# Kernel optimization log

Measured on AMD Instinct MI355X. Metric: run time of the kernel, lower is better.

Reference implementation:

```python
import jax, jax.numpy as jnp
from jax import lax
import numpy as np

D_MODEL = 1024
BATCH = 8
SEQ = 2048
DEPTH = 1
DEC_BATCH = 128
DEC_SEQ = 1

MIX_WIDTH = 2 * D_MODEL
CONV_CH = MIX_WIDTH // 2
CONV_GROUPS = 16
SHORT_CONV_W = 3
SSM_CH = MIX_WIDTH - CONV_CH
SSM_HEAD_DIM = 64
SSM_HEADS = SSM_CH // SSM_HEAD_DIM
SSM_GROUPS = 2
SSM_STATE = 128
SSM_CONV_W = 4
SSM_CHUNK = 128
XBC_CH = SSM_CH + 2 * SSM_GROUPS * SSM_STATE
IN_COLS = 3 * CONV_CH + SSM_CH + XBC_CH + SSM_HEADS
D_FF = 4 * D_MODEL
ALPHA = (2 * DEPTH) ** 0.25
BETA = (8 * DEPTH) ** -0.25
LN_EPS = 1e-5
RMS_EPS = 1e-5


def layer_norm(x, g, b):
    xf = x.astype(jnp.float32)
    mu = jnp.mean(xf, axis=-1, keepdims=True)
    var = jnp.mean(jnp.square(xf - mu), axis=-1, keepdims=True)
    y = (xf - mu) * lax.rsqrt(var + LN_EPS) * g.astype(jnp.float32) + b.astype(jnp.float32)
    return y.astype(x.dtype)


def group_rms_norm(x, w, n_groups):
    shape = x.shape
    xf = x.astype(jnp.float32).reshape(*shape[:-1], n_groups, shape[-1] // n_groups)
    xf = xf * lax.rsqrt(jnp.mean(jnp.square(xf), axis=-1, keepdims=True) + RMS_EPS)
    return (xf.reshape(shape) * w.astype(jnp.float32)).astype(x.dtype)


def causal_dwconv(inp, buf, w):
    k_w = w.shape[0]
    l_ = inp.shape[1]
    full = jnp.concatenate([buf.astype(inp.dtype), inp], axis=1)
    out = sum(full[:, k:k + l_] * w[k] for k in range(k_w))
    return out, full[:, l_:]


def ssd_chunked(xh, dt, a, bm, cm, s0):
    b_, l_, h_, p_ = xh.shape
    g_, n_ = bm.shape[2], bm.shape[3]
    e_ = h_ // g_
    cl = min(SSM_CHUNK, l_)
    nc = -(-l_ // cl)
    pad = nc * cl - l_
    padf = lambda t: jnp.pad(t, [(0, 0), (0, pad)] + [(0, 0)] * (t.ndim - 2))
    xdt = padf(xh.astype(jnp.float32) * dt[..., None]).reshape(b_, nc, cl, g_, e_, p_)
    dta = padf(dt * a).reshape(b_, nc, cl, g_, e_).transpose(0, 1, 3, 4, 2)
    bm = padf(bm.astype(jnp.float32)).reshape(b_, nc, cl, g_, n_)
    cm = padf(cm.astype(jnp.float32)).reshape(b_, nc, cl, g_, n_)
    acs = jnp.cumsum(dta, axis=-1)
    causal = jnp.tril(jnp.ones((cl, cl), dtype=bool))
    seg = acs[..., :, None] - acs[..., None, :]
    lmat = jnp.exp(jnp.where(causal, seg, -jnp.inf))
    cb = jnp.einsum('bcsgn,bctgn->bcgst', cm, bm)
    y_diag = jnp.einsum('bcgest,bctgep->bcsgep', cb[:, :, :, None] * lmat, xdt)
    decay_out = jnp.exp(acs[..., -1:] - acs)
    chunk_states = jnp.einsum('bcsgn,bcsgep->bcgepn', bm, xdt * decay_out.transpose(0, 1, 4, 2, 3)[..., None])
    chunk_decay = jnp.exp(acs[..., -1])

    def step(carry, inp):
        st, dec = inp
        return carry * dec[..., None, None] + st, carry

    s0g = s0.astype(jnp.float32).reshape(b_, g_, e_, p_, n_)
    s_final, s_prev = lax.scan(step, s0g, (jnp.moveaxis(chunk_states, 1, 0), jnp.moveaxis(chunk_decay, 1, 0)))
    s_prev = jnp.moveaxis(s_prev, 0, 1)
    c_dec = cm[:, :, :, :, None, :] * jnp.exp(acs).transpose(0, 1, 4, 2, 3)[..., None]
    y_off = jnp.einsum('bcsgen,bcgepn->bcsgep', c_dec, s_prev)
    y = (y_diag + y_off).reshape(b_, nc * cl, h_, p_)[:, :l_]
    return y, s_final.reshape(b_, h_, p_, n_)


def mixer(u, conv_buf, ssm_conv_buf, ssm_state, w_in, conv_w, conv_norm_w, ssm_conv_w, ssm_conv_b,
          dt_bias, a_log, d_skip, ssm_norm_w, w_out):
    b_, l_ = u.shape[0], u.shape[1]
    proj = jnp.einsum('bld,dk->blk', u, w_in)
    cuts = [CONV_CH, 2 * CONV_CH, 3 * CONV_CH, 3 * CONV_CH + SSM_CH, 3 * CONV_CH + SSM_CH + XBC_CH]
    gb, gc, hv, z, xbc, dt_raw = jnp.split(proj, cuts, axis=-1)
    cv, new_conv_buf = causal_dwconv(gc * hv, conv_buf, conv_w)
    y_conv = group_rms_norm(gb * cv, conv_norm_w, CONV_GROUPS)
    xbc_c, new_ssm_conv_buf = causal_dwconv(xbc, ssm_conv_buf, ssm_conv_w)
    xbc_c = jax.nn.silu(xbc_c + ssm_conv_b)
    xs, bm, cm = jnp.split(xbc_c, [SSM_CH, SSM_CH + SSM_GROUPS * SSM_STATE], axis=-1)
    xh = xs.reshape(b_, l_, SSM_HEADS, SSM_HEAD_DIM)
    bm = bm.reshape(b_, l_, SSM_GROUPS, SSM_STATE)
    cm = cm.reshape(b_, l_, SSM_GROUPS, SSM_STATE)
    dt = jax.nn.softplus(dt_raw.astype(jnp.float32) + dt_bias.astype(jnp.float32))
    a = -jnp.exp(a_log.astype(jnp.float32))
    y, new_state = ssd_chunked(xh, dt, a, bm, cm, ssm_state)
    y = y + xh.astype(jnp.float32) * d_skip.astype(jnp.float32)[:, None]
    y = y.reshape(b_, l_, SSM_CH) * jax.nn.silu(z.astype(jnp.float32))
    y_ssm = group_rms_norm(y, ssm_norm_w, SSM_GROUPS).astype(u.dtype)
    out = jnp.einsum('blk,kd->bld', jnp.concatenate([y_conv, y_ssm], axis=-1), w_out)
    return out, new_conv_buf, new_ssm_conv_buf, new_state.astype(ssm_state.dtype)


def decoder_layer(x, c, conv_buf, ssm_conv_buf, ssm_state, w_ada, b_ada, w_in, conv_w, conv_norm_w,
                  ssm_conv_w, ssm_conv_b, dt_bias, a_log, d_skip, ssm_norm_w, w_out,
                  ln1_g, ln1_b, w_up, w_down, ln2_g, ln2_b):
    mod = (c @ w_ada + b_ada)[:, None, :]
    sh1, sc1, g1, sh2, sc2, g2 = jnp.split(mod, 6, axis=-1)
    u = x * (1 + sc1) + sh1
    m, new_conv, new_ssm_conv, new_ssm = mixer(u, conv_buf, ssm_conv_buf, ssm_state, w_in, conv_w, conv_norm_w,
                                               ssm_conv_w, ssm_conv_b, dt_bias, a_log, d_skip, ssm_norm_w, w_out)
    x = layer_norm(ALPHA * x + (1 + g1) * m, ln1_g, ln1_b)
    v = x * (1 + sc2) + sh2
    hid = jnp.square(jax.nn.relu(jnp.einsum('bld,df->blf', v, w_up)))
    x = layer_norm(ALPHA * x + (1 + g2) * jnp.einsum('blf,fd->bld', hid, w_down), ln2_g, ln2_b)
    return x, new_conv, new_ssm_conv, new_ssm


def setup_inputs(seed: int = 0) -> dict:
    key = jax.random.key(seed)
    ks = jax.random.split(key, 32)
    f32 = jnp.float32
    nrm = lambda k, shape, s: jax.random.normal(k, shape, f32) * s
    dt0 = jnp.exp(jax.random.uniform(ks[20], (DEPTH, SSM_HEADS), f32, np.log(1e-3), np.log(1e-1)))
    return {
        'x_prompt': nrm(ks[0], (BATCH, SEQ, D_MODEL), 1.0),
        'x_sample': nrm(ks[1], (DEC_BATCH, DEC_SEQ, D_MODEL), 1.0),
        'state_conv': nrm(ks[2], (DEPTH, DEC_BATCH, SHORT_CONV_W - 1, CONV_CH), 1.0),
        'state_ssm_conv': nrm(ks[3], (DEPTH, DEC_BATCH, SSM_CONV_W - 1, XBC_CH), 1.0),
        'state_ssm': nrm(ks[4], (DEPTH, DEC_BATCH, SSM_HEADS, SSM_HEAD_DIM, SSM_STATE), 0.1),
        'c_prompt': nrm(ks[5], (BATCH, D_MODEL), 1.0),
        'c_sample': nrm(ks[6], (DEC_BATCH, D_MODEL), 1.0),
        'w_ada': nrm(ks[7], (DEPTH, D_MODEL, 6 * D_MODEL), 0.1 * D_MODEL ** -0.5),
        'b_ada': nrm(ks[8], (DEPTH, 6 * D_MODEL), 0.01),
        'w_in': nrm(ks[9], (DEPTH, D_MODEL, IN_COLS), D_MODEL ** -0.5),
        'conv_w': nrm(ks[10], (DEPTH, SHORT_CONV_W, CONV_CH), SHORT_CONV_W ** -0.5),
        'conv_norm_w': 1.0 + nrm(ks[11], (DEPTH, CONV_CH), 0.02),
        'ssm_conv_w': nrm(ks[12], (DEPTH, SSM_CONV_W, XBC_CH), SSM_CONV_W ** -0.5),
        'ssm_conv_b': nrm(ks[13], (DEPTH, XBC_CH), 0.01),
        'dt_bias': dt0 + jnp.log(-jnp.expm1(-dt0)),
        'a_log': jnp.log(jax.random.uniform(ks[14], (DEPTH, SSM_HEADS), f32, 1.0, 16.0)),
        'd_skip': 1.0 + nrm(ks[15], (DEPTH, SSM_HEADS), 0.02),
        'ssm_norm_w': 1.0 + nrm(ks[16], (DEPTH, SSM_CH), 0.02),
        'w_out': nrm(ks[17], (DEPTH, MIX_WIDTH, D_MODEL), BETA * MIX_WIDTH ** -0.5),
        'ln1_g': 1.0 + nrm(ks[18], (DEPTH, D_MODEL), 0.02),
        'ln1_b': nrm(ks[19], (DEPTH, D_MODEL), 0.01),
        'w_up': nrm(ks[21], (DEPTH, D_MODEL, D_FF), D_MODEL ** -0.5),
        'w_down': nrm(ks[22], (DEPTH, D_FF, D_MODEL), BETA * D_FF ** -0.5),
        'ln2_g': 1.0 + nrm(ks[23], (DEPTH, D_MODEL), 0.02),
        'ln2_b': nrm(ks[24], (DEPTH, D_MODEL), 0.01),
    }


def reference(x_prompt, x_sample, state_conv, state_ssm_conv, state_ssm, c_prompt, c_sample,
              w_ada, b_ada, w_in, conv_w, conv_norm_w, ssm_conv_w, ssm_conv_b, dt_bias, a_log, d_skip,
              ssm_norm_w, w_out, ln1_g, ln1_b, w_up, w_down, ln2_g, ln2_b):
    bp = x_prompt.shape[0]
    zero_conv = jnp.zeros((bp, SHORT_CONV_W - 1, CONV_CH), x_prompt.dtype)
    zero_ssm_conv = jnp.zeros((bp, SSM_CONV_W - 1, XBC_CH), x_prompt.dtype)
    zero_ssm = jnp.zeros((bp, SSM_HEADS, SSM_HEAD_DIM, SSM_STATE), state_ssm.dtype)
    hp, hs = x_prompt, x_sample
    p_conv, p_sconv, p_ssm, s_conv, s_sconv, s_ssm = [], [], [], [], [], []
    for i in range(DEPTH):
        lw = (w_ada[i], b_ada[i], w_in[i], conv_w[i], conv_norm_w[i], ssm_conv_w[i], ssm_conv_b[i],
              dt_bias[i], a_log[i], d_skip[i], ssm_norm_w[i], w_out[i], ln1_g[i], ln1_b[i],
              w_up[i], w_down[i], ln2_g[i], ln2_b[i])
        hp, pc, psc, pss = decoder_layer(hp, c_prompt, zero_conv, zero_ssm_conv, zero_ssm, *lw)
        hs, sc, ssc, sss = decoder_layer(hs, c_sample, state_conv[i], state_ssm_conv[i], state_ssm[i], *lw)
        p_conv.append(pc); p_sconv.append(psc); p_ssm.append(pss)
        s_conv.append(sc); s_sconv.append(ssc); s_ssm.append(sss)
    return (hp, hs, jnp.stack(p_conv), jnp.stack(p_sconv), jnp.stack(p_ssm),
            jnp.stack(s_conv), jnp.stack(s_sconv), jnp.stack(s_ssm))
```

## Files before the change

kernel.hip:

```cpp
#include <hip/hip_runtime.h>
#include <hip/hip_cooperative_groups.h>
#include <cstdio>
#include <cstdint>
namespace cg = cooperative_groups;
namespace pg8 {
#define PG8_LAS __attribute__((address_space(3)))
typedef unsigned short bf16_t;
typedef short bf16x8 __attribute__((ext_vector_type(8)));
typedef float f32x4 __attribute__((ext_vector_type(4)));
typedef unsigned u32x4 __attribute__((ext_vector_type(4)));
constexpr int BM = 256, BK = 64, HALF = 128, HTB = HALF * BK * 2  , STAGE_BYTES = 8 * HTB, NXCD = 8, WGM = 8;

__host__ __device__ __forceinline__ int lds_byte(int r, int c) { const int st = (r >> 4) * 2 + (c >> 5), rr = r & 15, cc = c & 31, ob = rr * 64 + cc * 2; return st * 1024 + (ob ^ (((ob >> 9) & 1) << 5)); }
__host__ __device__ __forceinline__ void stage_rc(int b, int& R, int& C) { const int st = b / 1024, sb = b % 1024, swz = sb ^ (((sb >> 9) & 1) << 5); R = (st >> 1) * 16 + swz / 64; C = (st & 1) * 32 + (swz % 64) / 2; }
__host__ __device__ __forceinline__ int perm32(int rho) { const int n = rho >> 4, i = rho & 15; return 8 * (i >> 2) + 4 * n + (i & 3); }

struct Unit { int pm, pn; };
struct Gemm { const bf16_t* A; const bf16_t* Bt; int M, N, K; };

struct StaticOrder {
    int nM, nN, nwg, G, c;
    __host__ __device__ void init(int M, int N, int G_, int c_) { nM = M / BM; nN = N / BM; nwg = nM * nN; G = G_; c = c_; }
    __host__ __device__ bool next(int i, Unit& u) const {
        const long L = (long)i * G + c; if (L >= nwg) return false;
// ... 179 lines not shown
#undef PG8_SA
#undef PG8_SB
#undef PG8_STAGE
#undef PG8_LDA
#undef PG8_LDB
#undef PG8_MMA
#undef PG8_WAIT_V
#undef PG8_WAIT_L
#undef PG8_BAR
#undef PG8_SCHED
}
}

#define LAS __attribute__((address_space(3)))
typedef unsigned short bf16_t;
typedef short bf16x8 __attribute__((ext_vector_type(8)));
typedef short bf16x4 __attribute__((ext_vector_type(4)));
typedef float f32x4 __attribute__((ext_vector_type(4)));
typedef unsigned u32x4 __attribute__((ext_vector_type(4)));
typedef unsigned u32x2 __attribute__((ext_vector_type(2)));

constexpr int DM = 1024, NP = 16384, NSMP = 128, NR = NP + NSMP, NINW = 5648, NINM = 5632, XBC = 1536, DFF = 4096, MIX = 2048;
constexpr float ALPHA = 1.189207115002721f, LN_EPS = 1e-5f, RMS_EPS = 1e-5f;
constexpr int NWAVES = 8, NTHREADS = 512;
constexpr int LDS_BYTES = 147456;
constexpr size_t O_Y = 0, O_NCP = 16908288, O_NSCP = 16924672, O_NSP = 16961536, O_NCS = 18010112, O_NSCS = 18272256, O_NSS = 18862080;
constexpr size_t MiB = 1u << 20;
constexpr size_t WS_WADA = 1 * MiB, WS_BT = 1 * MiB, WS_WIN = 13 * MiB, WS_WOUT = 24 * MiB, WS_WUP = 28 * MiB, WS_WDOWN = 36 * MiB;
constexpr size_t WS_CBF = 44 * MiB, WS_MOD = 45 * MiB, WS_DTRAW = 49 * MiB, WS_SXBC = 50 * MiB + 512 * 1024, WS_CDEC = 51 * MiB + 512 * 1024;
constexpr size_t WS_S0 = 52 * MiB, WS_S1 = 85 * MiB, WS_S2 = 118 * MiB, WS_S3 = 151 * MiB, WS_S4 = 200 * MiB, WS_S5 = 233 * MiB;

struct Args {
    const float* in[25]; float* out; unsigned char* ws; int ph_lo, ph_hi;
};
typedef const __attribute__((address_space(4))) Args* CArgs;
#define AP() ({ CArgs _p = (CArgs)__builtin_amdgcn_kernarg_segment_ptr(); asm volatile("" : "+s"(_p)); _p; })

__device__ __forceinline__ unsigned f2bf(float f) { unsigned u = __builtin_bit_cast(unsigned, f); return (u + 0x7fffu + ((u >> 16) & 1u)) >> 16; }
__device__ __forceinline__ unsigned pk2(float lo, float hi) { return pg8::cvt_pk_bf16(lo, hi); }
__device__ __forceinline__ float bflo(unsigned u) { return __builtin_bit_cast(float, u << 16); }
__device__ __forceinline__ float bfhi(unsigned u) { return __builtin_bit_cast(float, u & 0xffff0000u); }
__device__ __forceinline__ void unpack8(const u32x4 v, float* f) { f[0] = bflo(v.x); f[1] = bfhi(v.x); f[2] = bflo(v.y); f[3] = bfhi(v.y); f[4] = bflo(v.z); f[5] = bfhi(v.z); f[6] = bflo(v.w); f[7] = bfhi(v.w); }
__device__ __forceinline__ float wave_sum(float v) {
#pragma unroll
    for (int o = 1; o < 64; o <<= 1) v += __shfl_xor(v, o);
    return v;
}
__device__ __forceinline__ float siluf(float x) { return x / (1.0f + __expf(-x)); }
__device__ __forceinline__ float softplusf(float x) { return x > 20.f ? x : log1pf(__expf(x)); }
#define LDS_FENCE() asm volatile("s_waitcnt lgkmcnt(0)" ::: "memory")

__device__ __forceinline__ void transpose_item(const float* W, int ldw, int nblk, int K, bf16_t* WT, LAS float* scr, int item, int lane) {
    const int kb = item / nblk, nb = item % nblk, k0 = 64 * kb, n0 = 32 * nb;
#pragma unroll 8
    for (int i = 0; i < 32; ++i) { const int kk = 2 * i + (lane >> 5); scr[kk * 33 + (lane & 31)] = W[(size_t)(k0 + kk) * ldw + n0 + (lane & 31)]; }
    LDS_FENCE();
    const int c = lane & 7;
#pragma unroll
    for (int j = 0; j < 4; ++j) { const int n = (lane >> 3) + 8 * j; const LAS float* s = scr + (8 * c) * 33 + n;
        u32x4 o; o.x = pk2(s[0 * 33], s[1 * 33]); o.y = pk2(s[2 * 33], s[3 * 33]); o.z = pk2(s[4 * 33], s[5 * 33]); o.w = pk2(s[6 * 33], s[7 * 33]);
        *(u32x4*)(WT + (size_t)(n0 + n) * K + k0 + 8 * c) = o; }
    LDS_FENCE();
}

template <int KS, class Epi>
__device__ __forceinline__ void small_gemm(LAS float* red, const bf16_t* A, int lda, const bf16_t* Bt, int ldb, int Mtiles, int ntiles_total, int K, const Epi& epi, int it0, int itstride) {
    const int tid = threadIdx.x, wave = __builtin_amdgcn_readfirstlane(tid >> 6), lane = tid & 63, r16 = lane & 15, quad = lane >> 4;
    constexpr int TPW = 8 / KS;
    const int sub = wave / KS, ks = wave % KS, kchunk = K / KS;
    const int niter = (ntiles_total + TPW - 1) / TPW;
    for (int it = it0; it < niter; it += itstride) {
        const int tile = it * TPW + sub; const bool valid = tile < ntiles_total;
        f32x4 acc = {0.f, 0.f, 0.f, 0.f}; int mt = 0, nt = 0;
        if (valid) {
            mt = tile % Mtiles; nt = tile / Mtiles;
            const bf16_t* ap = A + (size_t)(mt * 16 + r16) * lda + ks * kchunk + quad * 8;
            const bf16_t* bp = Bt + (size_t)(nt * 16 + r16) * ldb + ks * kchunk + quad * 8;
            for (int k = 0; k < kchunk; k += 256) {
                bf16x8 a[8], b[8];
#pragma unroll
                for (int j = 0; j < 8; ++j) { a[j] = *(const bf16x8*)(ap + k + j * 32); b[j] = *(const bf16x8*)(bp + k + j * 32); }
#pragma unroll
                for (int j = 0; j < 8; ++j) acc = __builtin_amdgcn_mfma_f32_16x16x32_bf16(b[j], a[j], acc, 0, 0, 0);
            }
        }
        if constexpr (KS > 1) {
            *(LAS f32x4*)(red + (wave * 64 + lane) * 4) = acc;
            __syncthreads();
            if (ks == 0) {
#pragma unroll
                for (int q = 1; q < KS; ++q) acc += *(const LAS f32x4*)(red + ((wave + q) * 64 + lane) * 4);
            }
            __syncthreads();
        }
        if (valid && ks == 0) epi(mt * 16 + r16, nt * 16 + quad * 4, acc);
    }
}
struct EpiMod { float* mod; const float* b_ada;
    __device__ __forceinline__ void operator()(int row, int col, f32x4 v) const { if (row < 136) *(f32x4*)(mod + (size_t)row * 6144 + col) = v + *(const f32x4*)(b_ada + col); } };
struct EpiProjS { bf16_t *gb, *gc, *hv, *z, *xbc;
    __device__ __forceinline__ void operator()(int row, int col, f32x4 v) const {
        bf16_t* base; int ldc; int c = col;
        if (c < 1024) { base = gb; ldc = 1024; } else if (c < 2048) { base = gc; c -= 1024; ldc = 1024; } else if (c < 3072) { base = hv; c -= 2048; ldc = 1024; }
        else if (c < 4096) { base = z; c -= 3072; ldc = 1024; } else { base = xbc; c -= 4096; ldc = 1536; }
        u32x2 w; w.x = pk2(v[0], v[1]); w.y = pk2(v[2], v[3]); *(u32x2*)(base + (size_t)(NP + row) * ldc + c) = w; } };
struct EpiHidS { bf16_t* O;
    __device__ __forceinline__ void operator()(int row, int col, f32x4 v) const {
#pragma unroll
        for (int e = 0; e < 4; ++e) { const float a = fmaxf(v[e], 0.f); v[e] = a * a; }
        u32x2 w; w.x = pk2(v[0], v[1]); w.y = pk2(v[2], v[3]); *(u32x2*)(O + (size_t)(NP + row) * DFF + col) = w; } };
struct EpiResS { const float* base  ; float* out; const float* gate  ;
    __device__ __forceinline__ void operator()(int row, int col, f32x4 v) const {
        const f32x4 g = *(const f32x4*)(gate + (size_t)row * 6144 + col) + 1.0f; const f32x4 bs = *(const f32x4*)(base + (size_t)row * 1024 + col);
        *(f32x4*)(out + (size_t)row * 1024 + col) = bs * ALPHA + g * v; } };

__device__ __forceinline__ void dt_scan(const float* dtraw, int rowbase, int h, float dtb, float a, int lane, float& dt0, float& dt1, float& acs0, float& acs1, float& total) {
    const float r0 = dtraw[(size_t)(rowbase + 2 * lane) * 16 + h] + dtb, r1 = dtraw[(size_t)(rowbase + 2 * lane + 1) * 16 + h] + dtb;
    dt0 = softplusf(r0); dt1 = softplusf(r1);
    const float d0 = dt0 * a, d1 = dt1 * a;
    float incl = d0 + d1;
#pragma unroll
    for (int o = 1; o < 64; o <<= 1) { const float t = __shfl_up(incl, o); if (lane >= o) incl += t; }
    const float excl = incl - (d0 + d1);
    acs0 = excl + d0; acs1 = excl + d0 + d1;
    total = __shfl(incl, 63);
}

__device__ __forceinline__ void ln_row(const float* xrow, const float* g, const float* bta, int lane, f32x4 (&v)[4]) {
    const f32x4* xr = (const f32x4*)xrow + lane; float s = 0.f;
#pragma unroll
    for (int j = 0; j < 4; ++j) { v[j] = xr[64 * j]; s += (v[j].x + v[j].y) + (v[j].z + v[j].w); }
    const float mean = wave_sum(s) * (1.f / DM); float s2 = 0.f;
#pragma unroll
    for (int j = 0; j < 4; ++j) { v[j] = v[j] - mean; s2 += (v[j].x * v[j].x + v[j].y * v[j].y) + (v[j].z * v[j].z + v[j].w * v[j].w); }
    const float rstd = 1.f / sqrtf(wave_sum(s2) * (1.f / DM) + LN_EPS);
#pragma unroll
    for (int j = 0; j < 4; ++j) { const f32x4 gg = *((const f32x4*)g + lane + 64 * j), bb = *((const f32x4*)bta + lane + 64 * j); v[j] = v[j] * rstd * gg + bb; }
}

#define XB_TMO      128
#define XB_XCNT(j)  (256  + 64 * (j))
#define XB_XSUB(j)  (1280 + 64 * (j))
#define XB_XGEN(j)  (2304 + 64 * (j))
#define XB_TOP      3328
#define XB_TOPGEN   3392
#define XCD_BAR_WORDS 3456
#define XB_SPIN_CAP (1u << 18)

__device__ __forceinline__ unsigned xb_ld(unsigned* p)              { return __hip_atomic_load(p, __ATOMIC_RELAXED, __HIP_MEMORY_SCOPE_AGENT); }
__device__ __forceinline__ unsigned xb_add(unsigned* p, unsigned v) { return __hip_atomic_fetch_add(p, v, __ATOMIC_RELAXED, __HIP_MEMORY_SCOPE_AGENT); }
__device__ __forceinline__ unsigned xb_xcc_id() { return (unsigned)__builtin_amdgcn_s_getreg((3 << 11) | 20) & 0xFu; }
#define XB_SPIN(cond, bar) do { unsigned _sp = 0; while (cond) { __builtin_amdgcn_s_sleep(1); \
    if ((++_sp & 255u) == 0u) { if (xb_ld(&(bar)[XB_TMO])) break; if (_sp > XB_SPIN_CAP) { atomicAdd(&(bar)[XB_TMO], 1u); break; } } } } while (0)

struct XcdBarrier {
    unsigned* bar; unsigned x;
    volatile LAS unsigned* st;
};

__device__ __forceinline__ XcdBarrier xcd_barrier_post(unsigned* bar, volatile LAS unsigned* st) {
    XcdBarrier b; b.bar = bar; b.x = xb_xcc_id(); b.st = st;
    if (threadIdx.x == 0) (void)xb_add(&bar[XB_XCNT(b.x)], 1u);
    return b;
}
__device__ __forceinline__ void xcd_barrier_complete(unsigned* bar, unsigned x, unsigned& nloc, unsigned& nx) {
    const unsigned G = gridDim.x * gridDim.y * gridDim.z;
    unsigned sum, cnt, mine, sp = 0u;
    for (;;) {
        sum = 0u; cnt = 0u; mine = 0u;
#pragma unroll
        for (unsigned j = 0; j < 16; ++j) { const unsigned c = xb_ld(&bar[XB_XCNT(j)]); sum += c; cnt += (c > 0u) ? 1u : 0u; mine = (j == x) ? c : mine; }
        if (sum == G) break;
        __builtin_amdgcn_s_sleep(1);
        if ((++sp & 255u) == 0u) { if (xb_ld(&bar[XB_TMO])) break; if (sp > XB_SPIN_CAP) { atomicAdd(&bar[XB_TMO], 1u); break; } }
    }
    nloc = mine > 0u ? mine : 1u; nx = cnt > 0u ? cnt : 1u;
}

__device__ __forceinline__ void xcd_barrier(const XcdBarrier& b) {
    asm volatile("s_waitcnt vmcnt(0)" ::: "memory");
    __syncthreads();
    if (threadIdx.x == 0) {
        unsigned* bar = b.bar;
        __builtin_amdgcn_s_waitcnt(0);
// ... 139 lines not shown
                    for (int c4 = 0; c4 < 4; ++c4) { const f32x4 wv = wp[c4];
#pragma unroll
                        for (int q = 0; q < 4; ++q) acc[c4 * 4 + q] += u[e] * wv[q]; } }
            }
#pragma unroll
            for (int c = 0; c < 16; ++c) acc[c] = wave_sum(acc[c]);
            if (lane == 0) {
#pragma unroll
                for (int c4 = 0; c4 < 4; ++c4) *(f32x4*)(dtraw + (size_t)r * 16 + c4 * 4) = (f32x4){acc[c4 * 4], acc[c4 * 4 + 1], acc[c4 * 4 + 2], acc[c4 * 4 + 3]};
            }
        }
        __syncthreads();
    }
    SEAM(2);
    if (IN(3)) for (int rep_ = 0; rep_ < (((MK_DUPMASK >> 3) & 1) ? 2 : 1); ++rep_) { CArgs A_ = AP();
        pg8::Gemm g{ubf, WinT, NP, NINM, DM}; pg8::StaticOrder S; S.init(NP, NINM, G, bid);
        pg8::EpiProj E{gbB, gcB, hvB, zB, xbcB};
        pg8::gemm_phase<pg8::EpiProj, pg8::StaticOrder, true, true>(L, g, S, E);
        __syncthreads();
        EpiProjS ES{gbB, gcB, hvB, zB, xbcB};
        small_gemm<1>((LAS float*)L, ubf + (size_t)NP * DM, DM, WinT, DM, 8, 8 * 352, 1024, ES, (bid + 128) % G, G);
    }
    SEAM(3);
    if (IN(4)) for (int rep_ = 0; rep_ < (((MK_DUPMASK >> 4) & 1) ? 2 : 1); ++rep_) { CArgs A_ = AP();
        for (int T = gw; T < 2048 + 128; T += NGW) {
            const bool smp = T >= 2048; const int row0 = smp ? NP + (T - 2048) : T * 8, n = smp ? 1 : 8;
            const int b = row0 >> 11, t0 = row0 & 2047, c0 = 16 * lane;
            float cw[3][16], nw[16], p1[16], p2[16];
#pragma unroll
            for (int k = 0; k < 3; ++k)
#pragma unroll
                for (int q = 0; q < 4; ++q) { const f32x4 v = *(const f32x4*)(conv_w + k * 1024 + c0 + 4 * q); cw[k][4 * q] = v.x; cw[k][4 * q + 1] = v.y; cw[k][4 * q + 2] = v.z; cw[k][4 * q + 3] = v.w; }
#pragma unroll
            for (int q = 0; q < 4; ++q) { const f32x4 v = *(const f32x4*)(conv_norm_w + c0 + 4 * q); nw[4 * q] = v.x; nw[4 * q + 1] = v.y; nw[4 * q + 2] = v.z; nw[4 * q + 3] = v.w; }
            if (smp) {
                const float* st = state_conv + (size_t)(T - 2048) * 2048 + c0;
#pragma unroll
                for (int q = 0; q < 4; ++q) { const f32x4 a = *(const f32x4*)(st + 4 * q), bb = *(const f32x4*)(st + 1024 + 4 * q);
                    p2[4 * q] = a.x; p2[4 * q + 1] = a.y; p2[4 * q + 2] = a.z; p2[4 * q + 3] = a.w; p1[4 * q] = bb.x; p1[4 * q + 1] = bb.y; p1[4 * q + 2] = bb.z; p1[4 * q + 3] = bb.w; }
            } else if (t0 == 0) {
#pragma unroll
                for (int e = 0; e < 16; ++e) { p1[e] = 0.f; p2[e] = 0.f; }
            } else {
#pragma unroll
                for (int hh = 0; hh < 2; ++hh) {
                    float a[16], bb[16];
                    const size_t o2 = (size_t)(row0 - 2) * 1024 + c0 + 8 * hh, o1 = (size_t)(row0 - 1) * 1024 + c0 + 8 * hh;
                    unpack8(*(const u32x4*)(gcB + o2), a); unpack8(*(const u32x4*)(hvB + o2), a + 8);
                    unpack8(*(const u32x4*)(gcB + o1), bb); unpack8(*(const u32x4*)(hvB + o1), bb + 8);
#pragma unroll
                    for (int e = 0; e < 8; ++e) { p2[8 * hh + e] = a[e] * a[8 + e]; p1[8 * hh + e] = bb[e] * bb[8 + e]; }
                }
            }
            for (int i = 0; i < n; ++i) {
                const int row = row0 + i; float gv[16], cv[16], hv[16], ch[16], y[16];
                const size_t o = (size_t)row * 1024 + c0;
                unpack8(*(const u32x4*)(gbB + o), gv); unpack8(*(const u32x4*)(gbB + o + 8), gv + 8);
                unpack8(*(const u32x4*)(gcB + o), cv); unpack8(*(const u32x4*)(gcB + o + 8), cv + 8);
                unpack8(*(const u32x4*)(hvB + o), hv); unpack8(*(const u32x4*)(hvB + o + 8), hv + 8);
                float ss = 0.f;
#pragma unroll
                for (int e = 0; e < 16; ++e) { ch[e] = cv[e] * hv[e]; const float c3 = cw[0][e] * p2[e] + cw[1][e] * p1[e] + cw[2][e] * ch[e]; y[e] = gv[e] * c3; ss += y[e] * y[e]; }
                ss += __shfl_xor(ss, 1); ss += __shfl_xor(ss, 2);
                const float rstd = 1.0f / sqrtf(ss * (1.f / 64.f) + RMS_EPS);
                u32x4 w0, w1;
                w0.x = pk2(y[0] * rstd * nw[0], y[1] * rstd * nw[1]); w0.y = pk2(y[2] * rstd * nw[2], y[3] * rstd * nw[3]); w0.z = pk2(y[4] * rstd * nw[4], y[5] * rstd * nw[5]); w0.w = pk2(y[6] * rstd * nw[6], y[7] * rstd * nw[7]);
                w1.x = pk2(y[8] * rstd * nw[8], y[9] * rstd * nw[9]); w1.y = pk2(y[10] * rstd * nw[10], y[11] * rstd * nw[11]); w1.z = pk2(y[12] * rstd * nw[12], y[13] * rstd * nw[13]); w1.w = pk2(y[14] * rstd * nw[14], y[15] * rstd * nw[15]);
                *(u32x4*)(ymix + (size_t)row * MIX + c0) = w0; *(u32x4*)(ymix + (size_t)row * MIX + c0 + 8) = w1;
                if (smp) {
                    float* o0 = dout + O_NCS + (size_t)(T - 2048) * 2048 + c0;
#pragma unroll
                    for (int q = 0; q < 4; ++q) { *(f32x4*)(o0 + 4 * q) = (f32x4){p1[4 * q], p1[4 * q + 1], p1[4 * q + 2], p1[4 * q + 3]}; *(f32x4*)(o0 + 1024 + 4 * q) = (f32x4){ch[4 * q], ch[4 * q + 1], ch[4 * q + 2], ch[4 * q + 3]}; }
                } else if (t0 + i >= 2046) {
                    float* o0 = dout + O_NCP + (size_t)(b * 2 + (t0 + i - 2046)) * 1024 + c0;
#pragma unroll
                    for (int q = 0; q < 4; ++q) *(f32x4*)(o0 + 4 * q) = (f32x4){ch[4 * q], ch[4 * q + 1], ch[4 * q + 2], ch[4 * q + 3]};
                }
#pragma unroll
                for (int e = 0; e < 16; ++e) { p2[e] = p1[e]; p1[e] = ch[e]; }
            }
        }
        for (int T = gw; T < 3 * (2048 + 128); T += NGW) {
            const int j = T % 3, strip = T / 3; const bool smp = strip >= 2048;
            const int row0 = smp ? NP + (strip - 2048) : strip * 8;
            const int b = row0 >> 11, t0 = row0 & 2047, c0 = j * 512 + 8 * lane;
            float w[4][8], bias[8], q1[8], q2[8], q3[8];
#pragma unroll
            for (int k = 0; k < 4; ++k) { const f32x4 a = *(const f32x4*)(ssm_conv_w + k * XBC + c0), bb = *(const f32x4*)(ssm_conv_w + k * XBC + c0 + 4);
                w[k][0] = a.x; w[k][1] = a.y; w[k][2] = a.z; w[k][3] = a.w; w[k][4] = bb.x; w[k][5] = bb.y; w[k][6] = bb.z; w[k][7] = bb.w; }
            { const f32x4 a = *(const f32x4*)(ssm_conv_b + c0), bb = *(const f32x4*)(ssm_conv_b + c0 + 4);
              bias[0] = a.x; bias[1] = a.y; bias[2] = a.z; bias[3] = a.w; bias[4] = bb.x; bias[5] = bb.y; bias[6] = bb.z; bias[7] = bb.w; }
            if (smp) {
                const int sb = strip - 2048; const float* st = state_ssm_conv + (size_t)sb * 3 * XBC + c0;
#pragma unroll
                for (int e = 0; e < 8; ++e) { q3[e] = st[e]; q2[e] = st[XBC + e]; q1[e] = st[2 * XBC + e]; }
                float cur[8]; unpack8(*(const u32x4*)(xbcB + (size_t)row0 * XBC + c0), cur);
                float val[8];
#pragma unroll
                for (int e = 0; e < 8; ++e) val[e] = siluf(w[0][e] * q3[e] + w[1][e] * q2[e] + w[2][e] * q1[e] + w[3][e] * cur[e] + bias[e]);
                *(f32x4*)(sxbc + (size_t)sb * XBC + c0) = (f32x4){val[0], val[1], val[2], val[3]}; *(f32x4*)(sxbc + (size_t)sb * XBC + c0 + 4) = (f32x4){val[4], val[5], val[6], val[7]};
                float* o0 = dout + O_NSCS + (size_t)sb * 3 * XBC + c0;
                *(f32x4*)(o0) = (f32x4){q2[0], q2[1], q2[2], q2[3]}; *(f32x4*)(o0 + 4) = (f32x4){q2[4], q2[5], q2[6], q2[7]};
                *(f32x4*)(o0 + XBC) = (f32x4){q1[0], q1[1], q1[2], q1[3]}; *(f32x4*)(o0 + XBC + 4) = (f32x4){q1[4], q1[5], q1[6], q1[7]};
                *(f32x4*)(o0 + 2 * XBC) = (f32x4){cur[0], cur[1], cur[2], cur[3]}; *(f32x4*)(o0 + 2 * XBC + 4) = (f32x4){cur[4], cur[5], cur[6], cur[7]};
            } else {
                if (t0 == 0) {
#pragma unroll
                    for (int e = 0; e < 8; ++e) { q1[e] = 0.f; q2[e] = 0.f; q3[e] = 0.f; }
                } else {
                    unpack8(*(const u32x4*)(xbcB + (size_t)(row0 - 3) * XBC + c0), q3); unpack8(*(const u32x4*)(xbcB + (size_t)(row0 - 2) * XBC + c0), q2); unpack8(*(const u32x4*)(xbcB + (size_t)(row0 - 1) * XBC + c0), q1);
                }
                unsigned ov[8][4];
                float prev[8];
#pragma unroll
                for (int i = 0; i < 8; ++i) {
                    const int row = row0 + i; float cur[8], val[8];
                    unpack8(*(const u32x4*)(xbcB + (size_t)row * XBC + c0), cur);
#pragma unroll
                    for (int e = 0; e < 8; ++e) val[e] = siluf(w[0][e] * q3[e] + w[1][e] * q2[e] + w[2][e] * q1[e] + w[3][e] * cur[e] + bias[e]);
                    if (j == 2) { u32x4 o; o.x = pk2(val[0], val[1]); o.y = pk2(val[2], val[3]); o.z = pk2(val[4], val[5]); o.w = pk2(val[6], val[7]); *(u32x4*)(BC + (size_t)row * 512 + 8 * lane) = o; }
                    if (i & 1) {
#pragma unroll
                        for (int e = 0; e < 8; ++e) ov[e][i >> 1] = pk2(prev[e], val[e]);
                    } else {
#pragma unroll
                        for (int e = 0; e < 8; ++e) prev[e] = val[e];
                    }
                    if (t0 + i >= 2045) { float* o0 = dout + O_NSCP + (size_t)(b * 3 + (t0 + i - 2045)) * XBC + c0;
                        *(f32x4*)(o0) = (f32x4){cur[0], cur[1], cur[2], cur[3]}; *(f32x4*)(o0 + 4) = (f32x4){cur[4], cur[5], cur[6], cur[7]}; }
#pragma unroll
                    for (int e = 0; e < 8; ++e) { q3[e] = q2[e]; q2[e] = q1[e]; q1[e] = cur[e]; }
                }
                const int chunk = t0 >> 7, s0 = t0 & 127;
                if (j < 2) {
#pragma unroll
                    for (int e = 0; e < 8; ++e) *(u32x4*)(xT + ((size_t)((b * 16 + chunk) * 1024 + c0 + e)) * 128 + s0) = (u32x4){ov[e][0], ov[e][1], ov[e][2], ov[e][3]};
                } else if (lane < 32) {
#pragma unroll
                    for (int e = 0; e < 8; ++e) *(u32x4*)(BT + ((size_t)((b * 16 + chunk) * 256 + 8 * lane + e)) * 128 + s0) = (u32x4){ov[e][0], ov[e][1], ov[e][2], ov[e][3]};
                }
            }
        }
    }
    SEAM(4);
    if (IN(5)) for (int rep_ = 0; rep_ < (((MK_DUPMASK >> 5) & 1) ? 2 : 1); ++rep_) { CArgs A_ = AP();
        LAS float* wl = (LAS float*)(L + wave * 512);
        const int r16 = lane & 15, quad = lane >> 4;
        for (int item = bid; item < 2048; item += G) {
            const int h = item & 15, bc = item >> 4, g = h >> 3, rowbase = bc * 128;
            float dt0, dt1, a0, a1, tot; const float aa = -__expf(a_log[h]);
            dt_scan(dtraw, rowbase, h, dt_bias[h], aa, lane, dt0, dt1, a0, a1, tot);
            wl[2 * lane] = dt0 * __expf(tot - a0); wl[2 * lane + 1] = dt1 * __expf(tot - a1);
            if (wave == 0 && lane == 0) cdec[item] = __expf(tot);
            LDS_FENCE();
            f32x4 acc[4];
#pragma unroll
            for (int pt = 0; pt < 4; ++pt) acc[pt] = (f32x4){0.f, 0.f, 0.f, 0.f};
            const bf16_t* btp = BT + ((size_t)(bc * 256 + g * 128 + 16 * wave + r16)) * 128 + quad * 8;
            const bf16_t* xtp = xT + ((size_t)(bc * 1024 + h * 64 + r16)) * 128 + quad * 8;
#pragma unroll
            for (int kk = 0; kk < 4; ++kk) {
                const f32x4 wa = *(const LAS f32x4*)(wl + 32 * kk + quad * 8), wb = *(const LAS f32x4*)(wl + 32 * kk + quad * 8 + 4);
                const bf16x8 bfr = *(const bf16x8*)(btp + 32 * kk);
#pragma unroll
                for (int pt = 0; pt < 4; ++pt) {
                    const u32x4 raw = *(const u32x4*)(xtp + (size_t)pt * 16 * 128 + 32 * kk);
                    u32x4 sc; sc.x = pk2(bflo(raw.x) * wa.x, bfhi(raw.x) * wa.y); sc.y = pk2(bflo(raw.y) * wa.z, bfhi(raw.y) * wa.w);
                    sc.z = pk2(bflo(raw.z) * wb.x, bfhi(raw.z) * wb.y); sc.w = pk2(bflo(raw.w) * wb.z, bfhi(raw.w) * wb.w);
                    acc[pt] = __builtin_amdgcn_mfma_f32_16x16x32_bf16(bfr, __builtin_bit_cast(bf16x8, sc), acc[pt], 0, 0, 0);
                }
            }
#pragma unroll
            for (int pt = 0; pt < 4; ++pt) *(f32x4*)(CS + (size_t)item * 8192 + (pt * 16 + r16) * 128 + 16 * wave + quad * 4) = acc[pt];
            LDS_FENCE();
        }
    }
    SEAM(5);
    if (IN(6)) for (int rep_ = 0; rep_ < (((MK_DUPMASK >> 6) & 1) ? 2 : 1); ++rep_) { CArgs A_ = AP();
        for (int e = bid * NTHREADS + tid; e < 262144; e += G * NTHREADS) {
            const int n4 = e & 31, p = (e >> 5) & 63, h = (e >> 11) & 15, b = e >> 15;
            f32x4 cs[16]; float dc[16];
#pragma unroll
            for (int c = 0; c < 16; ++c) { cs[c] = *(const f32x4*)(CS + ((size_t)((b * 16 + c) * 16 + h)) * 8192 + p * 128 + n4 * 4); dc[c] = cdec[(b * 16 + c) * 16 + h]; }
            f32x4 S = {0.f, 0.f, 0.f, 0.f};
#pragma unroll
            for (int c = 0; c < 16; ++c) {
                u32x2 w; w.x = pk2(S.x, S.y); w.y = pk2(S.z, S.w);
                *(u32x2*)(Sprev + ((size_t)((b * 16 + c) * 16 + h)) * 8192 + p * 128 + n4 * 4) = w;
                S = S * dc[c] + cs[c];
            }
            *(f32x4*)(dout + O_NSP + ((size_t)((b * 16 + h) * 64 + p)) * 128 + n4 * 4) = S;
        }
    }
    SEAM(6);
    if (IN(7)) for (int rep_ = 0; rep_ < (((MK_DUPMASK >> 7) & 1) ? 2 : 1); ++rep_) { CArgs A_ = AP();
        LAS unsigned char* ysh = L + wave * (16 * 1032);
        LAS float* ldt = (LAS float*)(L + 132096); LAS float* lacs = (LAS float*)(L + 136192); LAS float* red = (LAS float*)(L + 140288);
        const int r16 = lane & 15, quad = lane >> 4;
        for (int item = bid; item < 256; item += G) {
            const int g = item & 1, bc = item >> 1, rowbase = bc * 128;
            { const int h = g * 8 + wave; float dt0, dt1, a0, a1, tot; const float aa = -__expf(a_log[h]);
              dt_scan(dtraw, rowbase, h, dt_bias[h], aa, lane, dt0, dt1, a0, a1, tot);
              ldt[wave * 128 + 2 * lane] = dt0; ldt[wave * 128 + 2 * lane + 1] = dt1; lacs[wave * 128 + 2 * lane] = a0; lacs[wave * 128 + 2 * lane + 1] = a1; }
            __syncthreads();
            const bf16_t* BCp = BC + (size_t)rowbase * 512;
            const int srow = 16 * wave + r16;
            bf16x8 cfr[4];
#pragma unroll
            for (int kk = 0; kk < 4; ++kk) cfr[kk] = *(const bf16x8*)(BCp + (size_t)srow * 512 + 256 + g * 128 + 32 * kk + quad * 8);
            f32x4 cbt[8];
#pragma unroll
            for (int tt = 0; tt < 8; ++tt) { cbt[tt] = (f32x4){0.f, 0.f, 0.f, 0.f};
                if (tt <= wave) {
#pragma unroll
                    for (int kk = 0; kk < 4; ++kk) { const bf16x8 bfr = *(const bf16x8*)(BCp + (size_t)(16 * tt + r16) * 512 + g * 128 + 32 * kk + quad * 8);
                        cbt[tt] = __builtin_amdgcn_mfma_f32_16x16x32_bf16(bfr, cfr[kk], cbt[tt], 0, 0, 0); } } }
            float ss = 0.f;
            for (int hh = 0; hh < 8; ++hh) {
                const int h = g * 8 + hh; const float acs_s = lacs[hh * 128 + srow], dsk = d_skip[h];
                bf16x8 gfr[4];
#pragma unroll
                for (int kk = 0; kk < 4; ++kk) {
                    unsigned pk[4];
#pragma unroll
                    for (int half = 0; half < 2; ++half) { const int tt = 2 * kk + half;
                        const f32x4 at = *(const LAS f32x4*)(lacs + hh * 128 + 16 * tt + quad * 4), dtt = *(const LAS f32x4*)(ldt + hh * 128 + 16 * tt + quad * 4);
// ... 37 lines not shown
            const float rstd = 1.0f / sqrtf(ss * (1.f / 512.f) + RMS_EPS);
            LDS_FENCE();
#pragma unroll 4
            for (int q = 0; q < 32; ++q) {
                const u32x2 yr = *(const LAS u32x2*)(ysh + r16 * 1032 + (q * 16 + quad * 4) * 2);
                const f32x4 nwv = *(const f32x4*)(ssm_norm_w + g * 512 + q * 16 + quad * 4);
                u32x2 o; o.x = pk2(bflo(yr.x) * rstd * nwv.x, bfhi(yr.x) * rstd * nwv.y); o.y = pk2(bflo(yr.y) * rstd * nwv.z, bfhi(yr.y) * rstd * nwv.w);
                *(u32x2*)(ymix + (size_t)(rowbase + srow) * MIX + 1024 + g * 512 + q * 16 + quad * 4) = o;
            }
            __syncthreads();
        }
        for (int item = bid; item < 256; item += G) {
            const int g = item & 1, sb = item >> 1, h = g * 8 + wave;
            const float dt = softplusf(dtraw[(size_t)(NP + sb) * 16 + h] + dt_bias[h]); const float dA = __expf(dt * -__expf(a_log[h]));
            const float* sx = sxbc + (size_t)sb * XBC;
            const int n4 = lane & 31, ph = lane >> 5;
            const f32x4 Bv = *(const f32x4*)(sx + 1024 + g * 128 + 4 * n4), Cv = *(const f32x4*)(sx + 1280 + g * 128 + 4 * n4);
            const float* sp = state_ssm + ((size_t)(sb * 16 + h) * 64) * 128 + 4 * n4; float* op = dout + O_NSS + ((size_t)(sb * 16 + h) * 64) * 128 + 4 * n4;
            float ymine = 0.f;
#pragma unroll 8
            for (int i = 0; i < 32; ++i) {
                const int p = i + 32 * ph; const float xv = sx[h * 64 + p] * dt;
                const f32x4 S = *(const f32x4*)(sp + (size_t)p * 128); const f32x4 Sn = S * dA + Bv * xv;
                *(f32x4*)(op + (size_t)p * 128) = Sn;
                float part = (Cv.x * Sn.x + Cv.y * Sn.y) + (Cv.z * Sn.z + Cv.w * Sn.w);
                part += __shfl_xor(part, 1); part += __shfl_xor(part, 2); part += __shfl_xor(part, 4); part += __shfl_xor(part, 8); part += __shfl_xor(part, 16);
                if ((lane & 31) == i) ymine = part;
            }
            const float xme = sx[h * 64 + lane];
            const float zz = bflo((unsigned)zB[(size_t)(NP + sb) * 1024 + h * 64 + lane]);
            const float y = (ymine + d_skip[h] * xme) * siluf(zz);
            const float s2 = wave_sum(y * y);
            if (lane == 0) red[wave] = s2;
            __syncthreads();
            float tot = 0.f;
#pragma unroll
            for (int q = 0; q < 8; ++q) tot += red[q];
            const float rstd = 1.0f / sqrtf(tot * (1.f / 512.f) + RMS_EPS);
            ymix[(size_t)(NP + sb) * MIX + 1024 + g * 512 + wave * 64 + lane] = (bf16_t)f2bf(y * rstd * ssm_norm_w[g * 512 + wave * 64 + lane]);
            __syncthreads();
        }
    }
    SEAM(7);
    if (IN(8)) for (int rep_ = 0; rep_ < (((MK_DUPMASK >> 8) & 1) ? 2 : 1); ++rep_) { CArgs A_ = AP();
        pg8::Gemm g{ymix, WoutT, NP, DM, MIX}; pg8::StaticOrder S; S.init(NP, DM, G, bid);
        pg8::EpiRes E{x_prompt, pre1, mod + 2048, ALPHA};
        pg8::gemm_phase<pg8::EpiRes, pg8::StaticOrder, true, true>(L, g, S, E);
        __syncthreads();
        EpiResS ES{x_sample, pre1 + (size_t)NP * DM, mod + 8 * 6144 + 2048};
        small_gemm<4>((LAS float*)L, ymix + (size_t)NP * MIX, MIX, WoutT, MIX, 8, 8 * 64, MIX, ES, bid, G);
    }
    SEAM(8);
    if (IN(9)) for (int rep_ = 0; rep_ < (((MK_DUPMASK >> 9) & 1) ? 2 : 1); ++rep_) { CArgs A_ = AP();
        for (int r = gw; r < NR; r += NGW) {
            f32x4 v[4]; ln_row(pre1 + (size_t)r * DM, ln1_g, ln1_b, lane, v);
            const float* mrow = mod + (size_t)(r < NP ? (r >> 11) : 8 + r - NP) * 6144;
#pragma unroll
            for (int j = 0; j < 4; ++j) { *((f32x4*)(Yf + (size_t)r * DM) + lane + 64 * j) = v[j];
                const f32x4 sh = *((const f32x4*)(mrow + 3072) + lane + 64 * j), sc = *((const f32x4*)(mrow + 4096) + lane + 64 * j);
                const f32x4 u = v[j] * (sc + 1.0f) + sh; u32x2 w; w.x = pk2(u.x, u.y); w.y = pk2(u.z, u.w); *((u32x2*)(vbf + (size_t)r * DM) + lane + 64 * j) = w; }
        }
    }
    SEAM(9);
    if (IN(10)) for (int rep_ = 0; rep_ < (((MK_DUPMASK >> 10) & 1) ? 2 : 1); ++rep_) { CArgs A_ = AP();
        pg8::Gemm g{vbf, WupT, NP, DFF, DM}; pg8::StaticOrder S; S.init(NP, DFF, G, bid);
        pg8::EpiHid E{hid, DFF};
        pg8::gemm_phase<pg8::EpiHid, pg8::StaticOrder, true, true>(L, g, S, E);
        __syncthreads();
        EpiHidS ES{hid};
        small_gemm<1>((LAS float*)L, vbf + (size_t)NP * DM, DM, WupT, DM, 8, 8 * 256, 1024, ES, bid, G);
    }
    SEAM(10);
    if (IN(11)) for (int rep_ = 0; rep_ < (((MK_DUPMASK >> 11) & 1) ? 2 : 1); ++rep_) { CArgs A_ = AP();
        pg8::Gemm g{hid, WdownT, NP, DM, DFF}; pg8::StaticOrder S; S.init(NP, DM, G, bid);
        pg8::EpiRes E{Yf, Yf, mod + 5120, ALPHA};
        pg8::gemm_phase<pg8::EpiRes, pg8::StaticOrder, true, true>(L, g, S, E);
        __syncthreads();
        EpiResS ES{Yf + (size_t)NP * DM, Yf + (size_t)NP * DM, mod + 8 * 6144 + 5120};
        small_gemm<4>((LAS float*)L, hid + (size_t)NP * DFF, DFF, WdownT, DFF, 8, 8 * 64, DFF, ES, bid, G);
    }
    SEAM(11);
    if (IN(12)) for (int rep_ = 0; rep_ < (((MK_DUPMASK >> 12) & 1) ? 2 : 1); ++rep_) { CArgs A_ = AP();
        for (int r = gw; r < NR; r += NGW) {
            f32x4 v[4]; ln_row(Yf + (size_t)r * DM, ln2_g, ln2_b, lane, v);
#pragma unroll
            for (int j = 0; j < 4; ++j) *((f32x4*)(Yf + (size_t)r * DM) + lane + 64 * j) = v[j];
        }
    }
#undef IN
#undef SEAM
}
#undef dout
#undef x_prompt
#undef x_sample
#undef state_conv
#undef state_ssm_conv
#undef state_ssm
#undef c_prompt
#undef c_sample
#undef w_ada
#undef b_ada
#undef w_in
#undef conv_w
#undef conv_norm_w
#undef ssm_conv_w
#undef ssm_conv_b
#undef dt_bias
#undef a_log
#undef d_skip
#undef ssm_norm_w
#undef w_out
#undef ln1_g
#undef ln1_b
#undef w_up
#undef w_down
#undef ln2_g
#undef ln2_b
#undef WadaT
#undef WinT
#undef WoutT
#undef WupT
#undef WdownT
#undef cbf
#undef mod
#undef dtraw
#undef sxbc
#undef cdec
#undef ubf
#undef xT
#undef vbf
#undef gbB
#undef CS
#undef pre1
#undef hid
#undef hvB
#undef xbcB
#undef Sprev
#undef zB
#undef BC
// ... 35 lines not shown
```

Baseline: 1.057 ms.

## Batch LayerNorm row loads, widen small-GEMM K unroll, restructure chunk-state MFMA

The LayerNorm phases now process four rows per wave, issuing all row loads before any reductions so more memory requests are in flight. The small GEMM unrolls 16 K-steps per iteration instead of 8. The chunk-state phase assigns each item to a single wave, which computes all eight N-tiles and reuses the scaled x fragments held in registers. Several loops also get extra unrolling. Together these aim to hide memory latency and raise parallelism, at the cost of more register pressure. The four-row LN loop assumes NR is a multiple of four.

```diff
diff --git a/kernel.hip b/kernel.hip
--- a/kernel.hip
+++ b/kernel.hip
@@ -255,7 +255,7 @@
 
 __device__ __forceinline__ void transpose_item(const float* W, int ldw, int nblk, int K, bf16_t* WT, LAS float* scr, int item, int lane) {
     const int kb = item / nblk, nb = item % nblk, k0 = 64 * kb, n0 = 32 * nb;
-#pragma unroll 8
+#pragma unroll
     for (int i = 0; i < 32; ++i) { const int kk = 2 * i + (lane >> 5); scr[kk * 33 + (lane & 31)] = W[(size_t)(k0 + kk) * ldw + n0 + (lane & 31)]; }
     LDS_FENCE();
     const int c = lane & 7;
@@ -279,12 +279,12 @@
             mt = tile % Mtiles; nt = tile / Mtiles;
             const bf16_t* ap = A + (size_t)(mt * 16 + r16) * lda + ks * kchunk + quad * 8;
             const bf16_t* bp = Bt + (size_t)(nt * 16 + r16) * ldb + ks * kchunk + quad * 8;
-            for (int k = 0; k < kchunk; k += 256) {
-                bf16x8 a[8], b[8];
-#pragma unroll
-                for (int j = 0; j < 8; ++j) { a[j] = *(const bf16x8*)(ap + k + j * 32); b[j] = *(const bf16x8*)(bp + k + j * 32); }
-#pragma unroll
-                for (int j = 0; j < 8; ++j) acc = __builtin_amdgcn_mfma_f32_16x16x32_bf16(b[j], a[j], acc, 0, 0, 0);
+            for (int k = 0; k < kchunk; k += 512) {
+                bf16x8 a[16], b[16];
+#pragma unroll
+                for (int j = 0; j < 16; ++j) { a[j] = *(const bf16x8*)(ap + k + j * 32); b[j] = *(const bf16x8*)(bp + k + j * 32); }
+#pragma unroll
+                for (int j = 0; j < 16; ++j) acc = __builtin_amdgcn_mfma_f32_16x16x32_bf16(b[j], a[j], acc, 0, 0, 0);
             }
         }
         if constexpr (KS > 1) {
@@ -329,10 +329,15 @@
     total = __shfl(incl, 63);
 }
 
-__device__ __forceinline__ void ln_row(const float* xrow, const float* g, const float* bta, int lane, f32x4 (&v)[4]) {
-    const f32x4* xr = (const f32x4*)xrow + lane; float s = 0.f;
-#pragma unroll
-    for (int j = 0; j < 4; ++j) { v[j] = xr[64 * j]; s += (v[j].x + v[j].y) + (v[j].z + v[j].w); }
+__device__ __forceinline__ void ln_load(const float* xrow, int lane, f32x4 (&v)[4]) {
+    const f32x4* xr = (const f32x4*)xrow + lane;
+#pragma unroll
+    for (int j = 0; j < 4; ++j) v[j] = xr[64 * j];
+}
+__device__ __forceinline__ void ln_apply(const float* g, const float* bta, int lane, f32x4 (&v)[4]) {
+    float s = 0.f;
+#pragma unroll
+    for (int j = 0; j < 4; ++j) s += (v[j].x + v[j].y) + (v[j].z + v[j].w);
     const float mean = wave_sum(s) * (1.f / DM); float s2 = 0.f;
 #pragma unroll
     for (int j = 0; j < 4; ++j) { v[j] = v[j] - mean; s2 += (v[j].x * v[j].x + v[j].y * v[j].y) + (v[j].z * v[j].z + v[j].w * v[j].w); }
@@ -578,6 +583,7 @@
                     for (int e = 0; e < 8; ++e) { p2[8 * hh + e] = a[e] * a[8 + e]; p1[8 * hh + e] = bb[e] * bb[8 + e]; }
                 }
             }
+#pragma unroll 2
             for (int i = 0; i < n; ++i) {
                 const int row = row0 + i; float gv[16], cv[16], hv[16], ch[16], y[16];
                 const size_t o = (size_t)row * 1024 + c0;
@@ -672,32 +678,39 @@
     if (IN(5)) for (int rep_ = 0; rep_ < (((MK_DUPMASK >> 5) & 1) ? 2 : 1); ++rep_) { CArgs A_ = AP();
         LAS float* wl = (LAS float*)(L + wave * 512);
         const int r16 = lane & 15, quad = lane >> 4;
-        for (int item = bid; item < 2048; item += G) {
+        for (int item = gw; item < 2048; item += NGW) {
             const int h = item & 15, bc = item >> 4, g = h >> 3, rowbase = bc * 128;
             float dt0, dt1, a0, a1, tot; const float aa = -__expf(a_log[h]);
             dt_scan(dtraw, rowbase, h, dt_bias[h], aa, lane, dt0, dt1, a0, a1, tot);
             wl[2 * lane] = dt0 * __expf(tot - a0); wl[2 * lane + 1] = dt1 * __expf(tot - a1);
-            if (wave == 0 && lane == 0) cdec[item] = __expf(tot);
+            if (lane == 0) cdec[item] = __expf(tot);
             LDS_FENCE();
-            f32x4 acc[4];
-#pragma unroll
-            for (int pt = 0; pt < 4; ++pt) acc[pt] = (f32x4){0.f, 0.f, 0.f, 0.f};
-            const bf16_t* btp = BT + ((size_t)(bc * 256 + g * 128 + 16 * wave + r16)) * 128 + quad * 8;
             const bf16_t* xtp = xT + ((size_t)(bc * 1024 + h * 64 + r16)) * 128 + quad * 8;
+            bf16x8 xs[4][4];
 #pragma unroll
             for (int kk = 0; kk < 4; ++kk) {
                 const f32x4 wa = *(const LAS f32x4*)(wl + 32 * kk + quad * 8), wb = *(const LAS f32x4*)(wl + 32 * kk + quad * 8 + 4);
-                const bf16x8 bfr = *(const bf16x8*)(btp + 32 * kk);
 #pragma unroll
                 for (int pt = 0; pt < 4; ++pt) {
                     const u32x4 raw = *(const u32x4*)(xtp + (size_t)pt * 16 * 128 + 32 * kk);
                     u32x4 sc; sc.x = pk2(bflo(raw.x) * wa.x, bfhi(raw.x) * wa.y); sc.y = pk2(bflo(raw.y) * wa.z, bfhi(raw.y) * wa.w);
                     sc.z = pk2(bflo(raw.z) * wb.x, bfhi(raw.z) * wb.y); sc.w = pk2(bflo(raw.w) * wb.z, bfhi(raw.w) * wb.w);
-                    acc[pt] = __builtin_amdgcn_mfma_f32_16x16x32_bf16(bfr, __builtin_bit_cast(bf16x8, sc), acc[pt], 0, 0, 0);
+                    xs[kk][pt] = __builtin_bit_cast(bf16x8, sc);
                 }
             }
-#pragma unroll
-            for (int pt = 0; pt < 4; ++pt) *(f32x4*)(CS + (size_t)item * 8192 + (pt * 16 + r16) * 128 + 16 * wave + quad * 4) = acc[pt];
+            const bf16_t* btp = BT + ((size_t)(bc * 256 + g * 128 + r16)) * 128 + quad * 8;
+#pragma unroll
+            for (int nt = 0; nt < 8; ++nt) {
+                f32x4 acc[4];
+#pragma unroll
+                for (int pt = 0; pt < 4; ++pt) acc[pt] = (f32x4){0.f, 0.f, 0.f, 0.f};
+#pragma unroll
+                for (int kk = 0; kk < 4; ++kk) { const bf16x8 bfr = *(const bf16x8*)(btp + (size_t)nt * 16 * 128 + 32 * kk);
+#pragma unroll
+                    for (int pt = 0; pt < 4; ++pt) acc[pt] = __builtin_amdgcn_mfma_f32_16x16x32_bf16(bfr, xs[kk][pt], acc[pt], 0, 0, 0); }
+#pragma unroll
+                for (int pt = 0; pt < 4; ++pt) *(f32x4*)(CS + (size_t)item * 8192 + (pt * 16 + r16) * 128 + 16 * nt + quad * 4) = acc[pt];
+            }
             LDS_FENCE();
         }
     }
@@ -841,13 +854,17 @@
     }
     SEAM(8);
     if (IN(9)) for (int rep_ = 0; rep_ < (((MK_DUPMASK >> 9) & 1) ? 2 : 1); ++rep_) { CArgs A_ = AP();
-        for (int r = gw; r < NR; r += NGW) {
-            f32x4 v[4]; ln_row(pre1 + (size_t)r * DM, ln1_g, ln1_b, lane, v);
-            const float* mrow = mod + (size_t)(r < NP ? (r >> 11) : 8 + r - NP) * 6144;
-#pragma unroll
-            for (int j = 0; j < 4; ++j) { *((f32x4*)(Yf + (size_t)r * DM) + lane + 64 * j) = v[j];
-                const f32x4 sh = *((const f32x4*)(mrow + 3072) + lane + 64 * j), sc = *((const f32x4*)(mrow + 4096) + lane + 64 * j);
-                const f32x4 u = v[j] * (sc + 1.0f) + sh; u32x2 w; w.x = pk2(u.x, u.y); w.y = pk2(u.z, u.w); *((u32x2*)(vbf + (size_t)r * DM) + lane + 64 * j) = w; }
+        for (int r0 = gw * 4; r0 < NR; r0 += NGW * 4) {
+            f32x4 v[4][4];
+#pragma unroll
+            for (int q = 0; q < 4; ++q) ln_load(pre1 + (size_t)(r0 + q) * DM, lane, v[q]);
+#pragma unroll
+            for (int q = 0; q < 4; ++q) { const int r = r0 + q; ln_apply(ln1_g, ln1_b, lane, v[q]);
+                const float* mrow = mod + (size_t)(r < NP ? (r >> 11) : 8 + r - NP) * 6144;
+#pragma unroll
+                for (int j = 0; j < 4; ++j) { *((f32x4*)(Yf + (size_t)r * DM) + lane + 64 * j) = v[q][j];
+                    const f32x4 sh = *((const f32x4*)(mrow + 3072) + lane + 64 * j), sc = *((const f32x4*)(mrow + 4096) + lane + 64 * j);
+                    const f32x4 u = v[q][j] * (sc + 1.0f) + sh; u32x2 w; w.x = pk2(u.x, u.y); w.y = pk2(u.z, u.w); *((u32x2*)(vbf + (size_t)r * DM) + lane + 64 * j) = w; } }
         }
     }
     SEAM(9);
@@ -870,10 +887,14 @@
     }
     SEAM(11);
     if (IN(12)) for (int rep_ = 0; rep_ < (((MK_DUPMASK >> 12) & 1) ? 2 : 1); ++rep_) { CArgs A_ = AP();
-        for (int r = gw; r < NR; r += NGW) {
-            f32x4 v[4]; ln_row(Yf + (size_t)r * DM, ln2_g, ln2_b, lane, v);
-#pragma unroll
-            for (int j = 0; j < 4; ++j) *((f32x4*)(Yf + (size_t)r * DM) + lane + 64 * j) = v[j];
+        for (int r0 = gw * 4; r0 < NR; r0 += NGW * 4) {
+            f32x4 v[4][4];
+#pragma unroll
+            for (int q = 0; q < 4; ++q) ln_load(Yf + (size_t)(r0 + q) * DM, lane, v[q]);
+#pragma unroll
+            for (int q = 0; q < 4; ++q) { ln_apply(ln2_g, ln2_b, lane, v[q]);
+#pragma unroll
+                for (int j = 0; j < 4; ++j) *((f32x4*)(Yf + (size_t)(r0 + q) * DM) + lane + 64 * j) = v[q][j]; }
         }
     }
 #undef IN
```

Measured after the change: 1.030 ms. -2.6%, faster.
